# Kernel optimization log

Hardware: AMD Instinct MI355X
Metric: run time of the kernel (lower is better)

## Reference

```python
"""One inference step of a 1-layer hybrid streaming encoder (parallel retention + short gated conv, ConvFFN, DeepNorm post-LN, adaLN conditioning).

Inputs:
  x_prompt (BATCH, SEQ, D_MODEL), x_sample (DEC_BATCH, DEC_SEQ, D_MODEL)
  c_prompt (BATCH, D_MODEL), c_sample (DEC_BATCH, D_MODEL)  per-sequence conditioning
  state_retention (DEPTH, DEC_BATCH, N_RET_HEADS, RET_QK_DIM, RET_V_DIM)  retention matrix state
  state_shortconv (DEPTH, DEC_BATCH, CONV_K-1, CONV_WIDTH)  last conv-input rows of the gated conv mixer
  state_ffn_conv  (DEPTH, DEC_BATCH, FFN_CONV_K-1, D_FF)    last up-projected rows of the ConvFFN
  weights (leading DEPTH axis except the trunk-input LayerNorm)
Output tuple:
  (y_prompt (BATCH, SEQ, D_MODEL), y_sample (DEC_BATCH, DEC_SEQ, D_MODEL),
   ret_state_prompt (DEPTH, BATCH, H, dk, dv), conv_state_prompt (DEPTH, BATCH, 2, CONV_WIDTH),
   ffn_state_prompt (DEPTH, BATCH, 2, D_FF),
   ret_state_sample (DEPTH, DEC_BATCH, H, dk, dv), conv_state_sample (DEPTH, DEC_BATCH, 2, CONV_WIDTH),
   ffn_state_sample (DEPTH, DEC_BATCH, 2, D_FF))
"""
import jax, jax.numpy as jnp
from jax import lax
import numpy as np

D_MODEL = 1024
BATCH = 16
SEQ = 2048
DEPTH = 1
DEC_BATCH = 16
DEC_SEQ = 32
PAST_LEN = 2048

CHUNK = 64
N_RET_HEADS = 4
RET_QK_DIM = D_MODEL // N_RET_HEADS
RET_V_DIM = 2 * RET_QK_DIM
RET_QK_WIDTH = N_RET_HEADS * RET_QK_DIM
RET_V_WIDTH = N_RET_HEADS * RET_V_DIM
CONV_WIDTH = D_MODEL
CONV_K = 3
FFN_CONV_K = 3
D_FF = 2816
ROPE_BASE = 10000.0
LN_EPS = 1e-5
ALPHA = (2.0 * DEPTH) ** 0.25
BETA = (8.0 * DEPTH) ** -0.25
SPLIT_SIZES = (RET_QK_WIDTH, RET_QK_WIDTH, RET_V_WIDTH, RET_V_WIDTH,
               CONV_WIDTH, CONV_WIDTH, CONV_WIDTH, D_MODEL, D_MODEL)
SPLIT_POINTS = tuple(int(s) for s in np.cumsum(SPLIT_SIZES)[:-1])
N_IN = int(sum(SPLIT_SIZES))


def _layer_norm(x, g, b):
    xf = x.astype(jnp.float32)
    mu = jnp.mean(xf, axis=-1, keepdims=True)
    var = jnp.mean(jnp.square(xf - mu), axis=-1, keepdims=True)
    return ((xf - mu) * lax.rsqrt(var + LN_EPS)).astype(x.dtype) * g + b


def _head_norm(o):
    mu = jnp.mean(o, axis=-1, keepdims=True)
    var = jnp.mean(jnp.square(o - mu), axis=-1, keepdims=True)
    return (o - mu) * lax.rsqrt(var + LN_EPS)


def _rotary(x, pos):
    half = x.shape[-1] // 2
    inv_freq = ROPE_BASE ** (-jnp.arange(half, dtype=jnp.float32) / half)
    ang = pos.astype(jnp.float32)[:, None] * inv_freq[None, :]
    cos = jnp.cos(ang)[None, :, None, :]
    sin = jnp.sin(ang)[None, :, None, :]
    x1, x2 = x[..., 0::2], x[..., 1::2]
    return jnp.stack([x1 * cos - x2 * sin, x1 * sin + x2 * cos], axis=-1).reshape(x.shape)


def _ret_log_decay():
    return jnp.log1p(-jnp.exp2(-5.0 - jnp.arange(N_RET_HEADS, dtype=jnp.float32)))


def _retention_block(q, k, v, state, log_g):
    L = q.shape[1]
    idx = jnp.arange(L, dtype=jnp.float32)
    diff = idx[:, None] - idx[None, :]
    decay = jnp.where(diff >= 0.0, jnp.exp(log_g[:, None, None] * jnp.maximum(diff, 0.0)), 0.0)
    scores = jnp.einsum("bqhd,bkhd->bhqk", q, k) * decay[None]
    inner = jnp.einsum("bhqk,bkhe->bqhe", scores, v)
    q_dec = jnp.exp(log_g[None, :] * (idx[:, None] + 1.0))
    cross = jnp.einsum("bqhd,bhde->bqhe", q, state) * q_dec[None, :, :, None]
    k_dec = jnp.exp(log_g[None, :] * (L - 1.0 - idx[:, None]))
    new_state = (jnp.exp(log_g * L)[None, :, None, None] * state
                 + jnp.einsum("bkhd,bkhe->bhde", k * k_dec[None, :, :, None], v))
    return inner + cross, new_state


def _retention_prompt(q, k, v, log_g):
    B, L, H, dk = q.shape
    dv = v.shape[-1]
    nc = L // CHUNK

    def to_chunks(t):
        return jnp.swapaxes(t.reshape(B, nc, CHUNK, H, t.shape[-1]), 0, 1)

    def step(S, qkv):
        qc, kc, vc = qkv
        o, S = _retention_block(qc, kc, vc, S, log_g)
        return S, o

    s0 = jnp.zeros((B, H, dk, dv), jnp.float32)
    s_fin, o = lax.scan(step, s0, (to_chunks(q), to_chunks(k), to_chunks(v)))
    o = jnp.swapaxes(o, 0, 1).reshape(B, L, H, dv)
    return o, s_fin


def _causal_dwconv(u, hist, w, b):
    K = w.shape[0]
    L = u.shape[1]
    full = jnp.concatenate([hist.astype(u.dtype), u], axis=1)
    y = b + sum(full[:, j:j + L] * w[j] for j in range(K))
    return y, full[:, -(K - 1):]


def _token_mixer(h, pos, s_ret, conv_hist, w_in, w_o_ret, conv_w, conv_b, w_o_conv, w_out, b_out):
    B, L, _ = h.shape
    proj = h @ w_in
    q, k, v, g, b_gate, c_gate, x_in, gate_ret, gate_conv = jnp.split(proj, SPLIT_POINTS, axis=-1)
    qf = _rotary(q.reshape(B, L, N_RET_HEADS, RET_QK_DIM).astype(jnp.float32), pos)
    kf = _rotary(k.reshape(B, L, N_RET_HEADS, RET_QK_DIM).astype(jnp.float32), pos) * (RET_QK_DIM ** -0.5)
    vf = v.reshape(B, L, N_RET_HEADS, RET_V_DIM).astype(jnp.float32)
    log_g = _ret_log_decay()
    if s_ret is None:
        o, s_new = _retention_prompt(qf, kf, vf, log_g)
    else:
        o, s_new = _retention_block(qf, kf, vf, s_ret.astype(jnp.float32), log_g)
    o = _head_norm(o).reshape(B, L, RET_V_WIDTH).astype(h.dtype)
    y_ret = (jax.nn.silu(g) * o) @ w_o_ret
    u = c_gate * x_in
    if conv_hist is None:
        conv_hist = jnp.zeros((B, CONV_K - 1, CONV_WIDTH), u.dtype)
    conv_out, hist_new = _causal_dwconv(u, conv_hist, conv_w, conv_b)
    y_conv = (b_gate * conv_out) @ w_o_conv
    merged = jax.nn.sigmoid(gate_ret) * y_ret + jax.nn.sigmoid(gate_conv) * y_conv
    return merged @ w_out + b_out, s_new, hist_new


def _conv_ffn(h, hist, w_up, conv_w, conv_b, w_down, b_down):
    a, gb = jnp.split(h @ w_up, 2, axis=-1)
    if hist is None:
        hist = jnp.zeros((h.shape[0], FFN_CONV_K - 1, D_FF), a.dtype)
    a_conv, hist_new = _causal_dwconv(a, hist, conv_w, conv_b)
    return (jax.nn.gelu(a_conv, approximate=False) * gb) @ w_down + b_down, hist_new


def _trunk(x, c, pos, ret_state, conv_state, ffn_state, p):
    (ln_in_g, ln_in_b, w_mod, b_mod, w_in, w_o_ret, conv_w, conv_b, w_o_conv,
     w_out, b_out, ln1_g, ln1_b, w_up, ffn_conv_w, ffn_conv_b, w_down, b_down,
     ln2_g, ln2_b) = p
    x = _layer_norm(x, ln_in_g, ln_in_b)
    rets, convs, ffns = [], [], []
    for l in range(DEPTH):
        mod = (c @ w_mod[l] + b_mod[l])[:, None, :]
        sh_t, sc_t, g_t, sh_c, sc_c, g_c = jnp.split(mod, 6, axis=-1)
        h = x * (1.0 + sc_t) + sh_t
        mix, s_new, ch_new = _token_mixer(
            h, pos,
            None if ret_state is None else ret_state[l],
            None if conv_state is None else conv_state[l],
            w_in[l], w_o_ret[l], conv_w[l], conv_b[l], w_o_conv[l], w_out[l], b_out[l])
        x = _layer_norm(ALPHA * x + g_t * mix, ln1_g[l], ln1_b[l])
        h2 = x * (1.0 + sc_c) + sh_c
        ffn, fh_new = _conv_ffn(h2, None if ffn_state is None else ffn_state[l],
                                w_up[l], ffn_conv_w[l], ffn_conv_b[l], w_down[l], b_down[l])
        x = _layer_norm(ALPHA * x + g_c * ffn, ln2_g[l], ln2_b[l])
        rets.append(s_new)
        convs.append(ch_new)
        ffns.append(fh_new)
    return x, jnp.stack(rets), jnp.stack(convs), jnp.stack(ffns)


def setup_inputs(seed: int = 0) -> dict:
    key = jax.random.key(seed)
    ks = jax.random.split(key, 32)

    def nrm(k, shape, s):
        return jax.random.normal(k, shape, jnp.float32) * s

    D = D_MODEL
    col_scale = jnp.concatenate([
        jnp.ones((2 * RET_QK_WIDTH,), jnp.float32),
        jnp.full((RET_V_WIDTH,), BETA, jnp.float32),
        jnp.ones((N_IN - 2 * RET_QK_WIDTH - RET_V_WIDTH,), jnp.float32)])
    return {
        "x_prompt": nrm(ks[0], (BATCH, SEQ, D), 1.0),
        "x_sample": nrm(ks[1], (DEC_BATCH, DEC_SEQ, D), 1.0),
        "c_prompt": nrm(ks[2], (BATCH, D), 1.0),
        "c_sample": nrm(ks[3], (DEC_BATCH, D), 1.0),
        "state_retention": nrm(ks[4], (DEPTH, DEC_BATCH, N_RET_HEADS, RET_QK_DIM, RET_V_DIM), 0.1),
        "state_shortconv": nrm(ks[5], (DEPTH, DEC_BATCH, CONV_K - 1, CONV_WIDTH), 1.0),
        "state_ffn_conv": nrm(ks[6], (DEPTH, DEC_BATCH, FFN_CONV_K - 1, D_FF), 1.0),
        "ln_in_g": 1.0 + nrm(ks[7], (D,), 0.01),
        "ln_in_b": nrm(ks[8], (D,), 0.01),
        "w_mod": nrm(ks[9], (DEPTH, D, 6 * D), 0.5 * D ** -0.5),
        "b_mod": nrm(ks[10], (DEPTH, 6 * D), 0.01),
        "w_in": nrm(ks[11], (DEPTH, D, N_IN), D ** -0.5) * col_scale,
        "w_o_ret": nrm(ks[12], (DEPTH, RET_V_WIDTH, D), BETA * RET_V_WIDTH ** -0.5),
        "conv_w": nrm(ks[13], (DEPTH, CONV_K, CONV_WIDTH), CONV_K ** -0.5),
        "conv_b": nrm(ks[14], (DEPTH, CONV_WIDTH), 0.01),
        "w_o_conv": nrm(ks[15], (DEPTH, CONV_WIDTH, D), BETA * CONV_WIDTH ** -0.5),
        "w_out": nrm(ks[16], (DEPTH, D, D), BETA * D ** -0.5),
        "b_out": nrm(ks[17], (DEPTH, D), 0.01),
        "ln1_g": 1.0 + nrm(ks[18], (DEPTH, D), 0.01),
        "ln1_b": nrm(ks[19], (DEPTH, D), 0.01),
        "w_up": nrm(ks[20], (DEPTH, D, 2 * D_FF), D ** -0.5),
        "ffn_conv_w": nrm(ks[21], (DEPTH, FFN_CONV_K, D_FF), FFN_CONV_K ** -0.5),
        "ffn_conv_b": nrm(ks[22], (DEPTH, D_FF), 0.01),
        "w_down": nrm(ks[23], (DEPTH, D_FF, D), BETA * D_FF ** -0.5),
        "b_down": nrm(ks[24], (DEPTH, D), 0.01),
        "ln2_g": 1.0 + nrm(ks[25], (DEPTH, D), 0.01),
        "ln2_b": nrm(ks[26], (DEPTH, D), 0.01),
    }


def reference(x_prompt, x_sample, c_prompt, c_sample, state_retention, state_shortconv, state_ffn_conv,
              ln_in_g, ln_in_b, w_mod, b_mod, w_in, w_o_ret, conv_w, conv_b, w_o_conv, w_out, b_out,
              ln1_g, ln1_b, w_up, ffn_conv_w, ffn_conv_b, w_down, b_down, ln2_g, ln2_b):
    p = (ln_in_g, ln_in_b, w_mod, b_mod, w_in, w_o_ret, conv_w, conv_b, w_o_conv,
         w_out, b_out, ln1_g, ln1_b, w_up, ffn_conv_w, ffn_conv_b, w_down, b_down,
         ln2_g, ln2_b)
    pos_prompt = jnp.arange(x_prompt.shape[1], dtype=jnp.int32)
    pos_sample = PAST_LEN + jnp.arange(x_sample.shape[1], dtype=jnp.int32)
    y_prompt, ret_p, conv_p, ffn_p = _trunk(x_prompt, c_prompt, pos_prompt, None, None, None, p)
    y_sample, ret_s, conv_s, ffn_s = _trunk(x_sample, c_sample, pos_sample,
                                            state_retention, state_shortconv, state_ffn_conv, p)
    return (y_prompt, y_sample, ret_p, conv_p, ffn_p, ret_s, conv_s, ffn_s)
```

## Files before the change

kernel.hip:

```cpp
#include <hip/hip_runtime.h>
#include <hip/hip_cooperative_groups.h>
#include <cstdio>
#include <cstdint>
namespace cg = cooperative_groups;

#define LAS __attribute__((address_space(3)))
typedef unsigned short bf16_t;
typedef short bf16x8 __attribute__((ext_vector_type(8)));
typedef float f32x4 __attribute__((ext_vector_type(4)));
typedef float f32x2 __attribute__((ext_vector_type(2)));
typedef unsigned u32x4 __attribute__((ext_vector_type(4)));
typedef unsigned u32x2 __attribute__((ext_vector_type(2)));

constexpr int T_ALL = 33280, T_PROMPT = 32768, DM = 1024, DFF = 2816;
constexpr float LN_EPS = 1e-5f;
constexpr float ALPHA = 1.189207115002721f;
constexpr size_t S1 = (size_t)T_ALL * 1024 * 2;
constexpr size_t OFF_WIN = 0, OFF_WCAT = 23068672, OFF_WOUT = 29360128, OFF_WUP = 31457280, OFF_WDOWN = 42991616;
constexpr size_t OFF_MODP = 62914560  , OFF_MOD = 55050240, OFF_ROT = 55836672, OFF_LNST = 57966592, OFF_RST = 58232832;
constexpr size_t OFF_ACT = 62914560;
constexpr size_t OFF_ACAT = OFF_ACT, OFF_Q = OFF_ACT + 3 * S1, OFF_K = OFF_ACT + 4 * S1, OFF_G = OFF_ACT + 3 * S1, OFF_R = OFF_ACT + 3 * S1, OFF_SC = OFF_ACT + 4 * S1;
constexpr size_t OFF_U = OFF_ACT + 5 * S1, OFF_MERGED = OFF_ACT + 5 * S1, OFF_MS32 = OFF_ACT + 6 * S1, OFF_RS_S = OFF_MS32 + (size_t)12 * 512 * 1024 * 4;
constexpr size_t OFF_X1 = OFF_ACT, OFF_AU = OFF_ACT + S1, OFF_GBF = OFF_AU + (size_t)T_ALL * DFF * 2;
constexpr size_t WS_NEED = OFF_GBF + (size_t)T_ALL * DFF * 2;
// ... 207 lines not shown
#pragma unroll
                for (int ai = 0; ai < 2; ++ai)
#pragma unroll
                    for (int m = 0; m < 4; ++m) { const int row = row0 + ai * 128 + m * 16;
                        store8(U + (size_t)row * 1024 + colt + cl, acc[ai][0][m][0] * acc[ai][1][m][0], acc[ai][0][m][1] * acc[ai][1][m][1]); }
            }
        } else {
            rs_store(acc, row0, u.pn * 128 + cl, R, SC);
        }
    }
};
struct EpiMerged {
    static constexpr bool PERM = true; static constexpr int HOOK_T = 32;
    const bf16_t *R, *SC; bf16_t* O; float* MS32; const bf16_t *Rs, *SCs;
    __device__ __forceinline__ void mid(f32x4 (&acc)[2][2][4][2], const Unit& u, int wr, int wc, int fr, int fq) const {
        asm volatile("" : "+v"(fr), "+v"(fq));
        const int row0 = u.pm * 256 + wr * 64 + fr, col0 = u.pn * 256 + wc * 32 + 8 * fq;
#pragma unroll
        for (int ai = 0; ai < 2; ++ai)
#pragma unroll
            for (int m = 0; m < 4; ++m) { const int row = row0 + ai * 128 + m * 16;
#pragma unroll
                for (int bj = 0; bj < 2; ++bj) { const u32x4 w = *(const u32x4*)(R + (size_t)row * 1024 + col0 + bj * 128);
                    acc[ai][bj][m][0] *= (f32x4){bf_lo(w.x), bf_hi(w.x), bf_lo(w.y), bf_hi(w.y)}; acc[ai][bj][m][1] *= (f32x4){bf_lo(w.z), bf_hi(w.z), bf_lo(w.w), bf_hi(w.w)}; }
                asm volatile("" ::: "memory"); }
    }
    __device__ __forceinline__ void operator()(const f32x4 (&acc)[2][2][4][2], const Unit& u, int wr, int wc, int fr, int fq) const {
        asm volatile("" : "+v"(fr), "+v"(fq));
        const int row0 = u.pm * 256 + wr * 64 + fr, col0 = u.pn * 256 + wc * 32 + 8 * fq;
        if (u.nkt != 48) {
            const bool ret = u.kt0 < 32;
#pragma unroll
            for (int ai = 0; ai < 2; ++ai)
#pragma unroll
                for (int m = 0; m < 4; ++m) { const int row = row0 + ai * 128 + m * 16;
#pragma unroll
                    for (int bj = 0; bj < 2; ++bj) { const u32x4 w = *(const u32x4*)(SCs + (size_t)(row - T_PROMPT) * 1024 + col0 + bj * 128);
                        u32x4 rw = (u32x4){0x3f803f80u, 0x3f803f80u, 0x3f803f80u, 0x3f803f80u};
                        if (ret) rw = *(const u32x4*)(Rs + (size_t)(row - T_PROMPT) * 1024 + col0 + bj * 128);
                        float* dst = MS32 + (size_t)(u.kt0 >> 2) * (512 * 1024) + (size_t)(row - T_PROMPT) * 1024 + col0 + bj * 128;
                        const f32x4 g0 = (f32x4){bf_lo(w.x) * bf_lo(rw.x), bf_hi(w.x) * bf_hi(rw.x), bf_lo(w.y) * bf_lo(rw.y), bf_hi(w.y) * bf_hi(rw.y)};
                        const f32x4 g1 = (f32x4){bf_lo(w.z) * bf_lo(rw.z), bf_hi(w.z) * bf_hi(rw.z), bf_lo(w.w) * bf_lo(rw.w), bf_hi(w.w) * bf_hi(rw.w)};
                        *(f32x4*)dst = acc[ai][bj][m][0] * g0; *(f32x4*)(dst + 4) = acc[ai][bj][m][1] * g1; }
                    asm volatile("" ::: "memory"); }
            return;
        }
#pragma unroll
        for (int ai = 0; ai < 2; ++ai)
#pragma unroll
            for (int m = 0; m < 4; ++m) { const int row = row0 + ai * 128 + m * 16;
#pragma unroll
                for (int bj = 0; bj < 2; ++bj) { const u32x4 w = *(const u32x4*)(SC + (size_t)row * 1024 + col0 + bj * 128);
                    store8(O + (size_t)row * 1024 + col0 + bj * 128, acc[ai][bj][m][0] * (f32x4){bf_lo(w.x), bf_hi(w.x), bf_lo(w.y), bf_hi(w.y)},
                           acc[ai][bj][m][1] * (f32x4){bf_lo(w.z), bf_hi(w.z), bf_lo(w.w), bf_hi(w.w)}); }
                asm volatile("" ::: "memory"); }
    }
};
struct EpiOut {
    static constexpr bool PERM = false; static constexpr int HOOK_T = -1;
    const float *x_prompt, *x_sample, *lnst, *ln_g, *ln_b, *bias, *mod; float* Z; float* ZS;
    __device__ __forceinline__ void mid(f32x4 (&)[2][2][4][2], const Unit&, int, int, int, int) const {}
    __device__ __forceinline__ void operator()(const f32x4 (&acc)[2][2][4][2], const Unit& u, int wr, int wc, int fr, int fq) const {
        asm volatile("" : "+v"(fr), "+v"(fq));
        const int row0 = u.pm * 256 + wr * 64 + fr, col0 = u.pn * 256 + wc * 32 + 4 * fq;
#pragma unroll
        for (int ai = 0; ai < 2; ++ai)
#pragma unroll
            for (int m = 0; m < 4; ++m) { const int row = row0 + ai * 128 + m * 16; const int s = row_seq(row);
                const float* xr = row < T_PROMPT ? x_prompt + (size_t)row * 1024 : x_sample + (size_t)(row - T_PROMPT) * 1024;
                const float mu = lnst[2 * row], rstd = lnst[2 * row + 1];
                const float* gt = mod + (size_t)s * 6144 + 2048;
#pragma unroll
                for (int bj = 0; bj < 2; ++bj)
#pragma unroll
                    for (int n = 0; n < 2; ++n) { const int c = col0 + bj * 128 + n * 16;
                        const f32x4 xv = *(const f32x4*)(xr + c), gv = *(const f32x4*)(ln_g + c), bv = *(const f32x4*)(ln_b + c), bo = *(const f32x4*)(bias + c), gg = *(const f32x4*)(gt + c);
                        const f32x4 xl = (xv - mu) * rstd * gv + bv;
                        if (u.nkt != 16) { f32x4 v = gg * acc[ai][bj][m][n]; if (u.kt0 == 0) v += xl * ALPHA + gg * bo;
                            *(f32x4*)(ZS + (size_t)(u.kt0 >> 2) * (512 * 1024) + (size_t)(row - T_PROMPT) * 1024 + c) = v; }
                        else *(f32x4*)(Z + (size_t)row * 1024 + c) = xl * ALPHA + gg * (acc[ai][bj][m][n] + bo); }
                asm volatile("" ::: "memory"); }
    }
};
struct EpiUp {
    static constexpr bool PERM = true; static constexpr int HOOK_T = -1;
    bf16_t *AU, *GB;
    __device__ __forceinline__ void mid(f32x4 (&)[2][2][4][2], const Unit&, int, int, int, int) const {}
    __device__ __forceinline__ void operator()(const f32x4 (&acc)[2][2][4][2], const Unit& u, int wr, int wc, int fr, int fq) const {
        asm volatile("" : "+v"(fr), "+v"(fq));
        const int row0 = u.pm * 256 + wr * 64 + fr; const int cl = wc * 32 + 8 * fq;
        bf16_t* base = (u.pn < 11) ? AU + u.pn * 256 : GB + (u.pn - 11) * 256;
#pragma unroll
        for (int ai = 0; ai < 2; ++ai)
#pragma unroll
            for (int m = 0; m < 4; ++m) { const int row = row0 + ai * 128 + m * 16;
#pragma unroll
                for (int bj = 0; bj < 2; ++bj) store8(base + (size_t)row * DFF + bj * 128 + cl, acc[ai][bj][m][0], acc[ai][bj][m][1]); }
    }
};
struct EpiDown {
    static constexpr bool PERM = false; static constexpr int HOOK_T = -1;
    const bf16_t* X1; const float *bias, *mod; float* Z; float* ZS;
    __device__ __forceinline__ void mid(f32x4 (&)[2][2][4][2], const Unit&, int, int, int, int) const {}
    __device__ __forceinline__ void operator()(const f32x4 (&acc)[2][2][4][2], const Unit& u, int wr, int wc, int fr, int fq) const {
        asm volatile("" : "+v"(fr), "+v"(fq));
        const int row0 = u.pm * 256 + wr * 64 + fr, col0 = u.pn * 256 + wc * 32 + 4 * fq;
#pragma unroll
        for (int ai = 0; ai < 2; ++ai)
#pragma unroll
            for (int m = 0; m < 4; ++m) { const int row = row0 + ai * 128 + m * 16; const int s = row_seq(row);
                const float* gc = mod + (size_t)s * 6144 + 5120;
#pragma unroll
                for (int bj = 0; bj < 2; ++bj)
#pragma unroll
                    for (int n = 0; n < 2; ++n) { const int c = col0 + bj * 128 + n * 16;
                        const u32x2 xw = *(const u32x2*)(X1 + (size_t)row * 1024 + c); const f32x4 bo = *(const f32x4*)(bias + c), gg = *(const f32x4*)(gc + c);
                        const f32x4 x1 = (f32x4){bf_lo(xw.x), bf_hi(xw.x), bf_lo(xw.y), bf_hi(xw.y)};
                        if (u.nkt != 44) { f32x4 v = gg * acc[ai][bj][m][n]; if (u.kt0 == 0) v += x1 * ALPHA + gg * bo;
                            *(f32x4*)(ZS + (size_t)(u.kt0 >> 2) * (512 * 1024) + (size_t)(row - T_PROMPT) * 1024 + c) = v; }
                        else *(f32x4*)(Z + (size_t)row * 1024 + c) = x1 * ALPHA + gg * (acc[ai][bj][m][n] + bo); }
                asm volatile("" ::: "memory"); }
    }
};

__device__ __forceinline__ int win_src_col(int n) {
    if (n < 4096) return n;
    if (n < 4352) return 6144 + (n - 4096);
    if (n < 6400) return 4096 + (n - 4352);
    if (n < 7168) return 6144 + 256 + (n - 6400);
    const int base = n < 9216 ? 7168 : 9216; const int r = n - base, p = r >> 8, w = r & 255;
    return w < 128 ? base + 128 * p + w : base + 1024 + 128 * p + (w - 128);
}
__device__ __forceinline__ void transpose_item(const float* W, int N, int k0, int nsrc0, bf16_t* WT, int ldk, int drow0, int kofs, LAS float* scr, int lane) {
    float tv[32];
#pragma unroll
    for (int i = 0; i < 32; ++i) tv[i] = W[(size_t)(k0 + 2 * i + (lane >> 5)) * N + nsrc0 + (lane & 31)];
#pragma unroll
    for (int i = 0; i < 32; ++i) scr[(2 * i + (lane >> 5)) * 33 + (lane & 31)] = tv[i];
    asm volatile("s_waitcnt lgkmcnt(0)" ::: "memory");
    const int c = lane & 7;
#pragma unroll
    for (int j = 0; j < 4; ++j) { const int n = (lane >> 3) + 8 * j; const LAS float* s = scr + (8 * c) * 33 + n;
        u32x4 o; o.x = cvt_pk_bf16(s[0 * 33], s[1 * 33]); o.y = cvt_pk_bf16(s[2 * 33], s[3 * 33]); o.z = cvt_pk_bf16(s[4 * 33], s[5 * 33]); o.w = cvt_pk_bf16(s[6 * 33], s[7 * 33]);
        *(u32x4*)(WT + (size_t)(drow0 + n) * ldk + kofs + k0 + 8 * c) = o; }
    asm volatile("s_waitcnt lgkmcnt(0)" ::: "memory");
}
__device__ __forceinline__ void phase0(const Params& p, LAS unsigned char* lds) {
    const int tid = threadIdx.x, wave = __builtin_amdgcn_readfirstlane(tid >> 6), lane = tid & 63;
    const int gw = blockIdx.x * 8 + wave, NGW = gridDim.x * 8;
    unsigned char* ws = p.ws;
    LAS float* scr = (LAS float*)(lds + wave * 8704);
    float* modp = (float*)(ws + OFF_MODP);
    constexpr int I_MOD = 1536, I_IN = 16 * 352, I_ORET = 32 * 32, I_OCONV = 16 * 32, I_OUT = 16 * 32, I_UP = 16 * 176, I_DOWN = 44 * 32;
    constexpr int NITEMS = I_MOD + I_IN + I_ORET + I_OCONV + I_OUT + I_UP + I_DOWN;
    for (int it = gw; it < NITEMS; it += NGW) {
        int r = it;
        if (r < I_MOD) {
            const int cgp = r % 96, kc = r / 96, n = cgp * 64 + lane, kb = kc * 64;
            float a[32];
#pragma unroll
            for (int s = 0; s < 32; ++s) a[s] = 0.f;
#pragma unroll 1
            for (int kq = 0; kq < 64; kq += 16) {
                float w[16];
#pragma unroll
                for (int j = 0; j < 16; ++j) w[j] = p.w_mod[(size_t)(kb + kq + j) * 6144 + n];
#pragma unroll
                for (int k = 0; k < 16; k += 4) {
#pragma unroll
                    for (int s = 0; s < 32; ++s) { const float* cp = (s < 16 ? p.c_prompt + s * 1024 : p.c_sample + (s - 16) * 1024) + kb + kq + k; const f32x4 cv = *(const f32x4*)cp;
                        a[s] += cv[0] * w[k] + cv[1] * w[k + 1] + cv[2] * w[k + 2] + cv[3] * w[k + 3]; }
                }
            }
// ... 255 lines not shown
                const float mu = s1 * (1.0f / 512.0f); const float var = fmaxf(s2 * (1.0f / 512.0f) - mu * mu, 0.f); const float rstd = 1.0f / sqrtf(var + LN_EPS);
                u32x4 r;
#pragma unroll
                for (int q = 0; q < 4; ++q) { const float g0 = bf_lo(gv[i][q]), g1 = bf_hi(gv[i][q]);
                    const float a0 = g0 * sigmoidf_(g0) * ((bf_lo(ov[i][q]) - mu) * rstd), a1 = g1 * sigmoidf_(g1) * ((bf_hi(ov[i][q]) - mu) * rstd);
                    r[q] = cvt_pk_bf16(a0, a1); }
                if (row < r1 && !dry) *(u32x4*)(ACAT + (size_t)row * 3072 + col) = r; }
        }
    } else {
        const int c = 8 * (cc - 256);
        float cb[8], w0[8], w1[8], w2[8], um1[8], um2[8];
#pragma unroll
        for (int e = 0; e < 8; ++e) { cb[e] = p.conv_b[c + e]; w0[e] = p.conv_w[c + e]; w1[e] = p.conv_w[1024 + c + e]; w2[e] = p.conv_w[2048 + c + e]; um1[e] = 0.f; um2[e] = 0.f; }
        { const int row = r0; const bool samp = row >= T_PROMPT; const int t = samp ? ((row - T_PROMPT) & 31) : (row & 2047); const int bl = samp ? ((row - T_PROMPT) >> 5) : (row >> 11);
          if (t >= 1) unpack8(*(const u32x4*)(U + (size_t)(row - 1) * 1024 + c), um1);
          if (t >= 2) unpack8(*(const u32x4*)(U + (size_t)(row - 2) * 1024 + c), um2);
          else if (t == 1 && samp) {
#pragma unroll
              for (int e = 0; e < 8; ++e) um2[e] = p.state_conv[((size_t)bl * 2 + 1) * 1024 + c + e]; } }
        for (int rb = r0; rb < r1; rb += 4) {
            u32x4 bg[4], uv[4];
#pragma unroll
            for (int i = 0; i < 4; ++i) { const int row = min(rb + i, r1 - 1);
                bg[i] = *(const u32x4*)(ACAT + (size_t)row * 3072 + 2048 + c); uv[i] = *(const u32x4*)(U + (size_t)row * 1024 + c); }
#pragma unroll
            for (int i = 0; i < 4; ++i) { const int row = rb + i;
                if (row < r1) {
                    const bool samp = row >= T_PROMPT; const int t = samp ? ((row - T_PROMPT) & 31) : (row & 2047); const int L = samp ? 32 : 2048; const int bl = samp ? ((row - T_PROMPT) >> 5) : (row >> 11);
                    if (t == 0) {
#pragma unroll
                        for (int e = 0; e < 8; ++e) { um1[e] = samp ? p.state_conv[((size_t)bl * 2 + 1) * 1024 + c + e] : 0.f; um2[e] = samp ? p.state_conv[((size_t)bl * 2) * 1024 + c + e] : 0.f; } }
                    float uc[8], bgf[8], res[8]; unpack8(uv[i], uc); unpack8(bg[i], bgf);
#pragma unroll
                    for (int e = 0; e < 8; ++e) { res[e] = bgf[e] * (cb[e] + w0[e] * um2[e] + w1[e] * um1[e] + w2[e] * uc[e]); um2[e] = um1[e]; um1[e] = uc[e]; }
                    if (!dry) { u32x4 r; r.x = cvt_pk_bf16(res[0], res[1]); r.y = cvt_pk_bf16(res[2], res[3]); r.z = cvt_pk_bf16(res[4], res[5]); r.w = cvt_pk_bf16(res[6], res[7]);
                        *(u32x4*)(ACAT + (size_t)row * 3072 + 2048 + c) = r;
                        if (t >= L - 2) { float* so = p.out + (samp ? OUT_CONVS : OUT_CONVP) + ((size_t)bl * 2 + (t - (L - 2))) * 1024 + c;
                            *(f32x4*)so = (f32x4){uc[0], uc[1], uc[2], uc[3]}; *(f32x4*)(so + 4) = (f32x4){uc[4], uc[5], uc[6], uc[7]}; } }
                } }
        }
    }
}

__device__ __forceinline__ void phase_ln1(const Params& p, const bool dry) {
    const int tid = threadIdx.x, wave = tid >> 6, lane = tid & 63;
    unsigned char* ws = p.ws;
    const float* mod = (const float*)(ws + OFF_MOD); bf16_t* X1 = (bf16_t*)(ws + OFF_X1);
    for (int rowb = (blockIdx.x * 8 + wave) * 4; rowb < T_ALL; rowb += gridDim.x * 32) {
        const int s = row_seq(rowb);
        f32x4 v[4][4]; float rstd[4];
#pragma unroll
        for (int rr = 0; rr < 4; ++rr)
#pragma unroll
            for (int j = 0; j < 4; ++j) {
                if (rowb < T_PROMPT) v[rr][j] = ((const f32x4*)(p.out + (size_t)(rowb + rr) * 1024))[lane + 64 * j];
                else { const float* zs = (const float*)(ws + OFF_MS32) + (size_t)(rowb + rr - T_PROMPT) * 1024;
                    v[rr][j] = (((const f32x4*)zs)[lane + 64 * j] + ((const f32x4*)(zs + 512 * 1024))[lane + 64 * j]) + (((const f32x4*)(zs + 2 * 512 * 1024))[lane + 64 * j] + ((const f32x4*)(zs + 3 * 512 * 1024))[lane + 64 * j]); } }
#pragma unroll
        for (int rr = 0; rr < 4; ++rr) { float sm = 0.f;
#pragma unroll
            for (int j = 0; j < 4; ++j) sm += (v[rr][j][0] + v[rr][j][1]) + (v[rr][j][2] + v[rr][j][3]);
            const float mean = wave_sum(sm) * (1.0f / 1024.0f); float s2 = 0.f;
#pragma unroll
            for (int j = 0; j < 4; ++j) { v[rr][j] = v[rr][j] - mean; s2 += (v[rr][j][0] * v[rr][j][0] + v[rr][j][1] * v[rr][j][1]) + (v[rr][j][2] * v[rr][j][2] + v[rr][j][3] * v[rr][j][3]); }
            rstd[rr] = 1.0f / sqrtf(wave_sum(s2) * (1.0f / 1024.0f) + LN_EPS); }
#pragma unroll
        for (int j = 0; j < 4; ++j) { const int c = 4 * (lane + 64 * j);
            const f32x4 gv = *(const f32x4*)(p.ln1_g + c), bv = *(const f32x4*)(p.ln1_b + c);
            const f32x4 sh = *(const f32x4*)(mod + (size_t)s * 6144 + 3072 + c), sc = *(const f32x4*)(mod + (size_t)s * 6144 + 4096 + c);
#pragma unroll
            for (int rr = 0; rr < 4; ++rr) { const int row = rowb + rr;
                const f32x4 x1 = v[rr][j] * rstd[rr] * gv + bv; const f32x4 hh = x1 * (sc + 1.0f) + sh;
                u32x2 w; w.x = cvt_pk_bf16(x1[0], x1[1]); w.y = cvt_pk_bf16(x1[2], x1[3]);
                u32x2 w2; w2.x = cvt_pk_bf16(hh[0], hh[1]); w2.y = cvt_pk_bf16(hh[2], hh[3]);
                if (!dry) { *(u32x2*)(X1 + (size_t)row * 1024 + c) = w; *(u32x2*)((bf16_t*)p.out + (size_t)row * 2048 + c) = w2; } } }
    }
}

__device__ __forceinline__ void phase_ffn_elem(const Params& p, const bool dry) {
    unsigned char* ws = p.ws;
    const bf16_t* AU = (const bf16_t*)(ws + OFF_AU); bf16_t* GBF = (bf16_t*)(ws + OFF_GBF);
    const int gt = blockIdx.x * 512 + threadIdx.x; const int NS = (gridDim.x * 512) / 352; const int stream = gt / 352, cc = gt % 352;
    if (stream >= NS) return;
    const int rows_per = (T_ALL + NS - 1) / NS; const int r0 = stream * rows_per; const int r1 = min(r0 + rows_per, T_ALL);
    if (r0 >= r1) return;
    const int c = 8 * cc;
    float cb[8], w0[8], w1[8], w2[8], am1[8], am2[8];
#pragma unroll
    for (int e = 0; e < 8; ++e) { cb[e] = p.ffn_conv_b[c + e]; w0[e] = p.ffn_conv_w[c + e]; w1[e] = p.ffn_conv_w[DFF + c + e]; w2[e] = p.ffn_conv_w[2 * DFF + c + e]; am1[e] = 0.f; am2[e] = 0.f; }
    { const int row = r0; const bool samp = row >= T_PROMPT; const int t = samp ? ((row - T_PROMPT) & 31) : (row & 2047); const int bl = samp ? ((row - T_PROMPT) >> 5) : (row >> 11);
      if (t >= 1) unpack8(*(const u32x4*)(AU + (size_t)(row - 1) * DFF + c), am1);
      if (t >= 2) unpack8(*(const u32x4*)(AU + (size_t)(row - 2) * DFF + c), am2);
      else if (t == 1 && samp) {
#pragma unroll
          for (int e = 0; e < 8; ++e) am2[e] = p.state_ffn[((size_t)bl * 2 + 1) * DFF + c + e]; } }
    for (int rb = r0; rb < r1; rb += 4) {
        u32x4 av[4], gv[4];
#pragma unroll
        for (int i = 0; i < 4; ++i) { const int row = min(rb + i, r1 - 1);
            av[i] = *(const u32x4*)(AU + (size_t)row * DFF + c); gv[i] = *(const u32x4*)(GBF + (size_t)row * DFF + c); }
#pragma unroll
        for (int i = 0; i < 4; ++i) { const int row = rb + i;
            if (row < r1) {
                const bool samp = row >= T_PROMPT; const int t = samp ? ((row - T_PROMPT) & 31) : (row & 2047); const int L = samp ? 32 : 2048; const int bl = samp ? ((row - T_PROMPT) >> 5) : (row >> 11);
                if (t == 0) {
#pragma unroll
                    for (int e = 0; e < 8; ++e) { am1[e] = samp ? p.state_ffn[((size_t)bl * 2 + 1) * DFF + c + e] : 0.f; am2[e] = samp ? p.state_ffn[((size_t)bl * 2) * DFF + c + e] : 0.f; } }
                float ac[8], gf[8], res[8]; unpack8(av[i], ac); unpack8(gv[i], gf);
#pragma unroll
                for (int e = 0; e < 8; ++e) { res[e] = gelu_f(cb[e] + w0[e] * am2[e] + w1[e] * am1[e] + w2[e] * ac[e]) * gf[e]; am2[e] = am1[e]; am1[e] = ac[e]; }
                if (!dry) { u32x4 r; r.x = cvt_pk_bf16(res[0], res[1]); r.y = cvt_pk_bf16(res[2], res[3]); r.z = cvt_pk_bf16(res[4], res[5]); r.w = cvt_pk_bf16(res[6], res[7]);
                    *(u32x4*)(GBF + (size_t)row * DFF + c) = r;
                    if (t >= L - 2) { float* so = p.out + (samp ? OUT_FFNS : OUT_FFNP) + ((size_t)bl * 2 + (t - (L - 2))) * DFF + c;
                        *(f32x4*)so = (f32x4){ac[0], ac[1], ac[2], ac[3]}; *(f32x4*)(so + 4) = (f32x4){ac[4], ac[5], ac[6], ac[7]}; } }
            } }
    }
}

__device__ __forceinline__ void phase_ln2(const Params& p, const bool dry) {
    const int tid = threadIdx.x, wave = tid >> 6, lane = tid & 63;
    for (int rowb = (blockIdx.x * 8 + wave) * 4; rowb < T_ALL; rowb += gridDim.x * 32) {
        f32x4 v[4][4]; float rstd[4];
#pragma unroll
        for (int rr = 0; rr < 4; ++rr)
#pragma unroll
            for (int j = 0; j < 4; ++j) {
                if (rowb < T_PROMPT) v[rr][j] = ((const f32x4*)(p.out + (size_t)(rowb + rr) * 1024))[lane + 64 * j];
                else { const float* zs = (const float*)(p.ws + OFF_AU) + (size_t)(rowb + rr - T_PROMPT) * 1024; f32x4 a = ((const f32x4*)zs)[lane + 64 * j];
#pragma unroll
                    for (int k = 1; k < 11; ++k) a += ((const f32x4*)(zs + (size_t)k * 512 * 1024))[lane + 64 * j];
                    v[rr][j] = a; } }
#pragma unroll
        for (int rr = 0; rr < 4; ++rr) { float sm = 0.f;
#pragma unroll
            for (int j = 0; j < 4; ++j) sm += (v[rr][j][0] + v[rr][j][1]) + (v[rr][j][2] + v[rr][j][3]);
            const float mean = wave_sum(sm) * (1.0f / 1024.0f); float s2 = 0.f;
#pragma unroll
            for (int j = 0; j < 4; ++j) { v[rr][j] = v[rr][j] - mean; s2 += (v[rr][j][0] * v[rr][j][0] + v[rr][j][1] * v[rr][j][1]) + (v[rr][j][2] * v[rr][j][2] + v[rr][j][3] * v[rr][j][3]); }
            rstd[rr] = 1.0f / sqrtf(wave_sum(s2) * (1.0f / 1024.0f) + LN_EPS); }
#pragma unroll
        for (int j = 0; j < 4; ++j) { const int c = 4 * (lane + 64 * j);
            const f32x4 gv = *(const f32x4*)(p.ln2_g + c), bv = *(const f32x4*)(p.ln2_b + c);
#pragma unroll
            for (int rr = 0; rr < 4; ++rr) if (!dry) ((f32x4*)(p.out + (size_t)(rowb + rr) * 1024))[lane + 64 * j] = v[rr][j] * rstd[rr] * gv + bv; }
    }
}

#define XB_TMO      128
#define XB_XCNT(j)  (256  + 64 * (j))
#define XB_XSUB(j)  (1280 + 64 * (j))
#define XB_XGEN(j)  (2304 + 64 * (j))
#define XB_TOP      3328
#define XB_TOPGEN   3392
#define XCD_BAR_WORDS 3456
#define XB_SPIN_CAP (1u << 22)
__device__ __forceinline__ unsigned xb_ld(unsigned* p)              { return __hip_atomic_load(p, __ATOMIC_RELAXED, __HIP_MEMORY_SCOPE_AGENT); }
__device__ __forceinline__ unsigned xb_add(unsigned* p, unsigned v) { return __hip_atomic_fetch_add(p, v, __ATOMIC_RELAXED, __HIP_MEMORY_SCOPE_AGENT); }
__device__ __forceinline__ unsigned xb_xcc_id() { return (unsigned)__builtin_amdgcn_s_getreg((3 << 11) | 20) & 0xFu; }
#define XB_SPIN(cond, bar) do { unsigned _sp = 0; while (cond) { __builtin_amdgcn_s_sleep(1); \
    if ((++_sp & 255u) == 0u) { if (xb_ld(&(bar)[XB_TMO])) break; if (_sp > XB_SPIN_CAP) { atomicAdd(&(bar)[XB_TMO], 1u); break; } } } } while (0)
struct XcdBarrier { unsigned* bar; unsigned x; volatile LAS unsigned* st; };
__device__ __forceinline__ XcdBarrier xcd_barrier_post(unsigned* bar, volatile LAS unsigned* st) {
    XcdBarrier b; b.bar = bar; b.x = xb_xcc_id(); b.st = st;
    if (threadIdx.x == 0) (void)xb_add(&bar[XB_XCNT(b.x)], 1u);
    return b;
}
__device__ __forceinline__ void xcd_barrier_complete(unsigned* bar, unsigned x, unsigned& nloc, unsigned& nx) {
    const unsigned G = gridDim.x * gridDim.y * gridDim.z;
    unsigned sum, cnt, mine, sp = 0u;
    for (;;) {
        sum = 0u; cnt = 0u; mine = 0u;
#pragma unroll
        for (unsigned j = 0; j < 16; ++j) { const unsigned c = xb_ld(&bar[XB_XCNT(j)]); sum += c; cnt += (c > 0u) ? 1u : 0u; mine = (j == x) ? c : mine; }
        if (sum == G) break;
        __builtin_amdgcn_s_sleep(1);
        if ((++sp & 255u) == 0u) { if (xb_ld(&bar[XB_TMO])) break; if (sp > XB_SPIN_CAP) { atomicAdd(&bar[XB_TMO], 1u); break; } }
    }
    nloc = mine > 0u ? mine : 1u; nx = cnt > 0u ? cnt : 1u;
}
__device__ __forceinline__ void xcd_barrier(const XcdBarrier& b) {
    asm volatile("s_waitcnt vmcnt(0)" ::: "memory");
    __syncthreads();
    if (threadIdx.x == 0) {
        unsigned* bar = b.bar;
        __builtin_amdgcn_s_waitcnt(0);
        unsigned nloc = b.st[0], nx = b.st[1];
        if (nloc == 0u) { xcd_barrier_complete(bar, b.x, nloc, nx); b.st[0] = nloc; b.st[1] = nx; }
        const unsigned old = xb_add(&bar[XB_XSUB(b.x)], 1u);
        const unsigned gen = old / nloc;
        if (old + 1u == (gen + 1u) * nloc) {
            __builtin_amdgcn_fence(__ATOMIC_RELEASE, "agent");
            asm volatile("s_waitcnt vmcnt(0)" ::: "memory");
            const unsigned og = xb_add(&bar[XB_TOP], 1u);
            const unsigned tg = og / nx;
            if (og + 1u == (tg + 1u) * nx) xb_add(&bar[XB_TOPGEN], 1u);
            else XB_SPIN(xb_ld(&bar[XB_TOPGEN]) == tg, bar);
            __builtin_amdgcn_fence(__ATOMIC_ACQUIRE, "agent");
            xb_add(&bar[XB_XGEN(b.x)], 1u);
            asm volatile("s_waitcnt vmcnt(0)" ::: "memory");
        } else {
            XB_SPIN(xb_ld(&bar[XB_XGEN(b.x)]) == gen, bar);
            __builtin_amdgcn_fence(__ATOMIC_ACQUIRE, "agent");
            asm volatile("s_waitcnt vmcnt(0)" ::: "memory");
        }
    }
    __syncthreads();
}

constexpr int NPHASES = 14;
#ifndef REP_MASK
#define REP_MASK 0
#endif
#ifndef PH_MASK
#define PH_MASK 0xFFFF
#endif
#define PH_ON(k) ((PH_MASK >> (k)) & 1)
__global__ void __launch_bounds__(512, 2) mega_fwd(Params p) {
    extern __shared__ __attribute__((aligned(16))) unsigned char shm[];
    LAS unsigned char* lds = (LAS unsigned char*)shm;
    cg::grid_group grid = cg::this_grid();
    unsigned char* ws = p.ws;
    if (threadIdx.x < 4) ((LAS unsigned*)(lds + LDS_BAR_OFF))[threadIdx.x] = 0u;
    __syncthreads();
    const XcdBarrier xbar = xcd_barrier_post((unsigned*)(ws + OFF_BAR), (volatile LAS unsigned*)(lds + LDS_BAR_OFF));
    const int G = gridDim.x, c = blockIdx.x;
    const int lo = p.ph_lo, hi = p.ph_hi;
#define PH_SYNC(k) do { if ((k) + 1 < hi) { if (lo > 1000) grid.sync(); else xcd_barrier(xbar); } } while (0)
    if (lo <= 0 && 0 < hi) { if constexpr (PH_ON(0)) { for (int rep = (p.rep_mask >> 0) & 1; rep >= 0; --rep) phase0(p, lds); } PH_SYNC(0); }
    if (lo <= 1 && 1 < hi) { if constexpr (PH_ON(1)) { for (int rep = (p.rep_mask >> 1) & 1; rep >= 0; --rep) phase1(p, lds); } PH_SYNC(1); }
    if (lo <= 2 && 2 < hi) { if constexpr (PH_ON(2)) { { pg8::Gemm g{(const bf16_t*)p.out, (const bf16_t*)(ws + OFF_WIN), T_ALL, 17 * 256, 1024, 1024}; pg8::StaticOrder S; S.init(g.M, g.N, G, c, g.K);
            EpiIn<0> E{(bf16_t*)(ws + OFF_Q), (bf16_t*)(ws + OFF_K), (bf16_t*)(ws + OFF_ACAT), nullptr, nullptr, nullptr, nullptr, (const float*)(ws + OFF_ROT)};
            S.total = S.nwg << ((p.rep_mask >> 2) & 1); pg8::gemm_phase(lds, g, S, E); } } PH_SYNC(2); }
    if (lo <= 3 && 3 < hi) { if constexpr (PH_ON(3)) { for (int rep = (p.rep_mask >> 3) & 1; rep >= 0; --rep) phase_retention(p, lds, rep > 0); } PH_SYNC(3); }
    if (lo <= 4 && 4 < hi) { if constexpr (PH_ON(4)) { { pg8::Gemm g{(const bf16_t*)p.out, (const bf16_t*)(ws + OFF_WIN) + (size_t)17 * 256 * 1024, T_ALL, 19 * 256, 1024, 1024}; pg8::StaticOrder S; S.init(g.M, g.N, G, c, g.K);
            EpiIn<1> E{nullptr, nullptr, (bf16_t*)(ws + OFF_ACAT), (bf16_t*)(ws + OFF_G), (bf16_t*)(ws + OFF_U), (bf16_t*)(ws + OFF_RS_S), (bf16_t*)(ws + OFF_RS_S) + 512 * 1024, nullptr};
            S.add_extra(128, 2, 19, 8); pg8::gemm_phase(lds, g, S, E); } } PH_SYNC(4); }
    if (lo <= 5 && 5 < hi) { if constexpr (PH_ON(5)) { for (int rep = (p.rep_mask >> 5) & 1; rep >= 0; --rep) phase_mix_elem(p, rep > 0); } PH_SYNC(5); }
    if (lo <= 6 && 6 < hi) { if constexpr (PH_ON(6)) { { pg8::Gemm g{(const bf16_t*)p.out, (const bf16_t*)(ws + OFF_WIN) + (size_t)36 * 256 * 1024, T_PROMPT, 8 * 256, 1024, 1024}; pg8::StaticOrder S; S.init(g.M, g.N, G, c, g.K);
            EpiIn<2> E{nullptr, nullptr, nullptr, nullptr, nullptr, (bf16_t*)(ws + OFF_R), (bf16_t*)(ws + OFF_SC), nullptr};
            S.total = S.nwg << ((p.rep_mask >> 6) & 1); pg8::gemm_phase(lds, g, S, E); } } PH_SYNC(6); }
    if (lo <= 7 && 7 < hi) { if constexpr (PH_ON(7)) { { pg8::Gemm g{(const bf16_t*)(ws + OFF_ACAT), (const bf16_t*)(ws + OFF_WCAT), T_ALL, 1024, 3072, 3072}; pg8::StaticOrder S; S.init(g.M, g.N, G, c, g.K);
            EpiMerged E{(const bf16_t*)(ws + OFF_R), (const bf16_t*)(ws + OFF_SC), (bf16_t*)(ws + OFF_MERGED), (float*)(ws + OFF_MS32), (const bf16_t*)(ws + OFF_RS_S), (const bf16_t*)(ws + OFF_RS_S) + 512 * 1024};
            S.split_tail(2, 4); pg8::gemm_phase(lds, g, S, E); }
            xcd_barrier(xbar);
            { const float* ms = (const float*)(ws + OFF_MS32); bf16_t* mo = (bf16_t*)(ws + OFF_MERGED) + (size_t)T_PROMPT * 1024;
              for (int i = blockIdx.x * 512 + threadIdx.x; i < 512 * 1024 / 4; i += gridDim.x * 512) { f32x4 v = ((const f32x4*)ms)[i];
#pragma unroll
                  for (int k = 1; k < 12; ++k) v += ((const f32x4*)(ms + (size_t)k * 512 * 1024))[i];
                  u32x2 w; w.x = cvt_pk_bf16(v[0], v[1]); w.y = cvt_pk_bf16(v[2], v[3]); ((u32x2*)mo)[i] = w; } } } PH_SYNC(7); }
    if (lo <= 8 && 8 < hi) { if constexpr (PH_ON(8)) { { pg8::Gemm g{(const bf16_t*)(ws + OFF_MERGED), (const bf16_t*)(ws + OFF_WOUT), T_ALL, 1024, 1024, 1024}; pg8::StaticOrder S; S.init(g.M, g.N, G, c, g.K);
            EpiOut E{p.x_prompt, p.x_sample, (const float*)(ws + OFF_LNST), p.ln_in_g, p.ln_in_b, p.b_out, (const float*)(ws + OFF_MOD), p.out, (float*)(ws + OFF_MS32)};
            S.split_tail(2, 4); pg8::gemm_phase(lds, g, S, E); } } PH_SYNC(8); }
    if (lo <= 9 && 9 < hi) { if constexpr (PH_ON(9)) { for (int rep = (p.rep_mask >> 9) & 1; rep >= 0; --rep) phase_ln1(p, rep > 0); } PH_SYNC(9); }
    if (lo <= 10 && 10 < hi) { if constexpr (PH_ON(10)) { { pg8::Gemm g{(const bf16_t*)p.out, (const bf16_t*)(ws + OFF_WUP), T_ALL, 5632, 1024, 2048}; pg8::StaticOrder S; S.init(g.M, g.N, G, c, g.K);
            EpiUp E{(bf16_t*)(ws + OFF_AU), (bf16_t*)(ws + OFF_GBF)};
            S.total = S.nwg << ((p.rep_mask >> 10) & 1); pg8::gemm_phase(lds, g, S, E); } } PH_SYNC(10); }
    if (lo <= 11 && 11 < hi) { if constexpr (PH_ON(11)) { for (int rep = (p.rep_mask >> 11) & 1; rep >= 0; --rep) phase_ffn_elem(p, rep > 0); } PH_SYNC(11); }
    if (lo <= 12 && 12 < hi) { if constexpr (PH_ON(12)) { { pg8::Gemm g{(const bf16_t*)(ws + OFF_GBF), (const bf16_t*)(ws + OFF_WDOWN), T_ALL, 1024, DFF, DFF}; pg8::StaticOrder S; S.init(g.M, g.N, G, c, g.K);
            EpiDown E{(const bf16_t*)(ws + OFF_X1), p.b_down, (const float*)(ws + OFF_MOD), p.out, (float*)(ws + OFF_AU)};
            S.split_tail(2, 4); pg8::gemm_phase(lds, g, S, E); } } PH_SYNC(12); }
    if (lo <= 13 && 13 < hi) { if constexpr (PH_ON(13)) { for (int rep = (p.rep_mask >> 13) & 1; rep >= 0; --rep) phase_ln2(p, rep > 0); } PH_SYNC(13); }
}

extern "C" void kernel_launch(void* const* d_in, const int* in_sizes, int n_in, void* d_out, int out_size, void* d_ws, size_t ws_size, hipStream_t stream) {
    static int grid = 0;
    if (grid == 0) {
        if (n_in != 27 || ws_size < WS_NEED) { fprintf(stderr, "kernel_launch: n_in %d ws %zu (need %zu)\n", n_in, ws_size, (size_t)WS_NEED); grid = -1; return; }
        int dev = 0, cus = 0, per_cu = 0;
        hipGetDevice(&dev); hipDeviceGetAttribute(&cus, hipDeviceAttributeMultiprocessorCount, dev);
        if (hipFuncSetAttribute((const void*)mega_fwd, hipFuncAttributeMaxDynamicSharedMemorySize, LDS_BYTES) != hipSuccess) { fprintf(stderr, "hipFuncSetAttribute failed\n"); grid = -1; return; }
        if (hipOccupancyMaxActiveBlocksPerMultiprocessor(&per_cu, (const void*)mega_fwd, 512, LDS_BYTES) != hipSuccess || per_cu < 1) { fprintf(stderr, "occupancy query: %d\n", per_cu); per_cu = 1; }
        (void)hipGetLastError();
        grid = cus * 1;
    }
    if (grid < 0) return;
    Params p{};
    const float** f = (const float**)&p;
    for (int i = 0; i < 27; ++i) f[i] = (const float*)d_in[i];
    p.out = (float*)d_out; p.ws = (unsigned char*)d_ws; p.ph_lo = 0; p.ph_hi = NPHASES; p.rep_mask = REP_MASK; p.pad = 0;
    if (hipMemsetAsync((char*)d_ws + OFF_BAR, 0, XCD_BAR_WORDS * 4, stream) != hipSuccess) { fprintf(stderr, "memset failed\n"); return; }
    void* args[] = {&p};
    hipError_t e = hipLaunchCooperativeKernel((const void*)mega_fwd, dim3(grid), dim3(512), args, LDS_BYTES, stream);
    if (e != hipSuccess) fprintf(stderr, "cooperative launch failed: %s (grid %d)\n", hipGetErrorString(e), grid);
}
```

Baseline: 2.502 ms.

## Split-K the up-projection tail and fold partial sums into the ConvFFN pass

The up-projection GEMM now uses split_tail so the sample tail tiles are split along K. Those partial fp32 tiles are written into slab scratch inside the output buffer. The ConvFFN elementwise phase sums the four partials on the fly for sample rows instead of reading bf16 AU/GB. It also reweights its row partitioning so each sample row costs six prompt rows. The aim is to fill idle CUs during the GEMM tail, at the cost of extra fp32 partial traffic and heavier reads in the elementwise phase.

```diff
diff --git a/kernel.hip b/kernel.hip
--- a/kernel.hip
+++ b/kernel.hip
@@ -313,13 +313,29 @@
                 asm volatile("" ::: "memory"); }
     }
 };
+__device__ __forceinline__ float* up_slab(float* ybase, int kp, int r, int pn) { const int sidx = (kp * 512 + r) * 22 + pn; return (float*)((char*)ybase + (size_t)(sidx >> 1) * 4096 + 2048 + (sidx & 1) * 1024); }
+__device__ __forceinline__ u32x4 up_slab_sum8(const float* ybase, int r, int pn, int col) {
+    f32x4 a = (f32x4){0.f, 0.f, 0.f, 0.f}, b = a;
+#pragma unroll
+    for (int kp = 0; kp < 4; ++kp) { const float* sp = up_slab((float*)ybase, kp, r, pn) + col; a += *(const f32x4*)sp; b += *(const f32x4*)(sp + 4); }
+    u32x4 w; w.x = cvt_pk_bf16(a[0], a[1]); w.y = cvt_pk_bf16(a[2], a[3]); w.z = cvt_pk_bf16(b[0], b[1]); w.w = cvt_pk_bf16(b[2], b[3]); return w;
+}
 struct EpiUp {
     static constexpr bool PERM = true; static constexpr int HOOK_T = -1;
-    bf16_t *AU, *GB;
+    bf16_t *AU, *GB; float* YB;
     __device__ __forceinline__ void mid(f32x4 (&)[2][2][4][2], const Unit&, int, int, int, int) const {}
     __device__ __forceinline__ void operator()(const f32x4 (&acc)[2][2][4][2], const Unit& u, int wr, int wc, int fr, int fq) const {
         asm volatile("" : "+v"(fr), "+v"(fq));
         const int row0 = u.pm * 256 + wr * 64 + fr; const int cl = wc * 32 + 8 * fq;
+        if (u.nkt != 16) {
+#pragma unroll
+            for (int ai = 0; ai < 2; ++ai)
+#pragma unroll
+                for (int m = 0; m < 4; ++m) { const int r = row0 + ai * 128 + m * 16 - T_PROMPT; float* sp = up_slab(YB, u.kt0 >> 2, r, u.pn);
+#pragma unroll
+                    for (int bj = 0; bj < 2; ++bj) { *(f32x4*)(sp + bj * 128 + cl) = acc[ai][bj][m][0]; *(f32x4*)(sp + bj * 128 + cl + 4) = acc[ai][bj][m][1]; } }
+            return;
+        }
         bf16_t* base = (u.pn < 11) ? AU + u.pn * 256 : GB + (u.pn - 11) * 256;
 #pragma unroll
         for (int ai = 0; ai < 2; ++ai)
@@ -741,39 +757,43 @@
     const bf16_t* AU = (const bf16_t*)(ws + OFF_AU); bf16_t* GBF = (bf16_t*)(ws + OFF_GBF);
     const int gt = blockIdx.x * 512 + threadIdx.x; const int NS = (gridDim.x * 512) / 352; const int stream = gt / 352, cc = gt % 352;
     if (stream >= NS) return;
-    const int rows_per = (T_ALL + NS - 1) / NS; const int r0 = stream * rows_per; const int r1 = min(r0 + rows_per, T_ALL);
+    constexpr int UNITS = T_PROMPT + 6 * (T_ALL - T_PROMPT);
+    const int u0 = (int)(((long)stream * UNITS) / NS), u1 = (int)(((long)(stream + 1) * UNITS) / NS);
+    const int r0 = u0 <= T_PROMPT ? u0 : T_PROMPT + (u0 - T_PROMPT + 5) / 6, r1 = u1 <= T_PROMPT ? u1 : T_PROMPT + (u1 - T_PROMPT + 5) / 6;
     if (r0 >= r1) return;
     const int c = 8 * cc;
     float cb[8], w0[8], w1[8], w2[8], am1[8], am2[8];
 #pragma unroll
     for (int e = 0; e < 8; ++e) { cb[e] = p.ffn_conv_b[c + e]; w0[e] = p.ffn_conv_w[c + e]; w1[e] = p.ffn_conv_w[DFF + c + e]; w2[e] = p.ffn_conv_w[2 * DFF + c + e]; am1[e] = 0.f; am2[e] = 0.f; }
     { const int row = r0; const bool samp = row >= T_PROMPT; const int t = samp ? ((row - T_PROMPT) & 31) : (row & 2047); const int bl = samp ? ((row - T_PROMPT) >> 5) : (row >> 11);
-      if (t >= 1) unpack8(*(const u32x4*)(AU + (size_t)(row - 1) * DFF + c), am1);
-      if (t >= 2) unpack8(*(const u32x4*)(AU + (size_t)(row - 2) * DFF + c), am2);
+      if (t >= 1) unpack8(samp ? up_slab_sum8(p.out, row - 1 - T_PROMPT, c >> 8, c & 255) : *(const u32x4*)(AU + (size_t)(row - 1) * DFF + c), am1);
+      if (t >= 2) unpack8(samp ? up_slab_sum8(p.out, row - 2 - T_PROMPT, c >> 8, c & 255) : *(const u32x4*)(AU + (size_t)(row - 2) * DFF + c), am2);
       else if (t == 1 && samp) {
 #pragma unroll
           for (int e = 0; e < 8; ++e) am2[e] = p.state_ffn[((size_t)bl * 2 + 1) * DFF + c + e]; } }
-    for (int rb = r0; rb < r1; rb += 4) {
-        u32x4 av[4], gv[4];
-#pragma unroll
-        for (int i = 0; i < 4; ++i) { const int row = min(rb + i, r1 - 1);
-            av[i] = *(const u32x4*)(AU + (size_t)row * DFF + c); gv[i] = *(const u32x4*)(GBF + (size_t)row * DFF + c); }
-#pragma unroll
-        for (int i = 0; i < 4; ++i) { const int row = rb + i;
-            if (row < r1) {
-                const bool samp = row >= T_PROMPT; const int t = samp ? ((row - T_PROMPT) & 31) : (row & 2047); const int L = samp ? 32 : 2048; const int bl = samp ? ((row - T_PROMPT) >> 5) : (row >> 11);
-                if (t == 0) {
-#pragma unroll
-                    for (int e = 0; e < 8; ++e) { am1[e] = samp ? p.state_ffn[((size_t)bl * 2 + 1) * DFF + c + e] : 0.f; am2[e] = samp ? p.state_ffn[((size_t)bl * 2) * DFF + c + e] : 0.f; } }
-                float ac[8], gf[8], res[8]; unpack8(av[i], ac); unpack8(gv[i], gf);
-#pragma unroll
-                for (int e = 0; e < 8; ++e) { res[e] = gelu_f(cb[e] + w0[e] * am2[e] + w1[e] * am1[e] + w2[e] * ac[e]) * gf[e]; am2[e] = am1[e]; am1[e] = ac[e]; }
-                if (!dry) { u32x4 r; r.x = cvt_pk_bf16(res[0], res[1]); r.y = cvt_pk_bf16(res[2], res[3]); r.z = cvt_pk_bf16(res[4], res[5]); r.w = cvt_pk_bf16(res[6], res[7]);
-                    *(u32x4*)(GBF + (size_t)row * DFF + c) = r;
-                    if (t >= L - 2) { float* so = p.out + (samp ? OUT_FFNS : OUT_FFNP) + ((size_t)bl * 2 + (t - (L - 2))) * DFF + c;
-                        *(f32x4*)so = (f32x4){ac[0], ac[1], ac[2], ac[3]}; *(f32x4*)(so + 4) = (f32x4){ac[4], ac[5], ac[6], ac[7]}; } }
-            } }
-    }
+#define FFN_GROUP(REND, LOADS) \
+    for (; rb < (REND); rb += 4) { \
+        u32x4 av[4], gv[4]; \
+        _Pragma("unroll") for (int i = 0; i < 4; ++i) { const int row = min(rb + i, (REND) - 1); LOADS } \
+        _Pragma("unroll") for (int i = 0; i < 4; ++i) { const int row = rb + i; \
+            if (row < (REND)) { \
+                const bool samp = row >= T_PROMPT; const int t = samp ? ((row - T_PROMPT) & 31) : (row & 2047); const int L = samp ? 32 : 2048; const int bl = samp ? ((row - T_PROMPT) >> 5) : (row >> 11); \
+                if (t == 0) { \
+                    _Pragma("unroll") for (int e = 0; e < 8; ++e) { am1[e] = samp ? p.state_ffn[((size_t)bl * 2 + 1) * DFF + c + e] : 0.f; am2[e] = samp ? p.state_ffn[((size_t)bl * 2) * DFF + c + e] : 0.f; } } \
+                float ac[8], gf[8], res[8]; unpack8(av[i], ac); unpack8(gv[i], gf); \
+                _Pragma("unroll") for (int e = 0; e < 8; ++e) { res[e] = gelu_f(cb[e] + w0[e] * am2[e] + w1[e] * am1[e] + w2[e] * ac[e]) * gf[e]; am2[e] = am1[e]; am1[e] = ac[e]; } \
+                if (!dry) { u32x4 r; r.x = cvt_pk_bf16(res[0], res[1]); r.y = cvt_pk_bf16(res[2], res[3]); r.z = cvt_pk_bf16(res[4], res[5]); r.w = cvt_pk_bf16(res[6], res[7]); \
+                    *(u32x4*)(GBF + (size_t)row * DFF + c) = r; \
+                    if (t >= L - 2) { float* so = p.out + (samp ? OUT_FFNS : OUT_FFNP) + ((size_t)bl * 2 + (t - (L - 2))) * DFF + c; \
+                        *(f32x4*)so = (f32x4){ac[0], ac[1], ac[2], ac[3]}; *(f32x4*)(so + 4) = (f32x4){ac[4], ac[5], ac[6], ac[7]}; } } \
+            } } \
+    }
+    int rb = r0;
+    { const int rp = min(r1, T_PROMPT);
+      FFN_GROUP(rp, av[i] = *(const u32x4*)(AU + (size_t)row * DFF + c); gv[i] = *(const u32x4*)(GBF + (size_t)row * DFF + c);) }
+    rb = max(r0, T_PROMPT);
+    FFN_GROUP(r1, av[i] = up_slab_sum8(p.out, row - T_PROMPT, c >> 8, c & 255); gv[i] = up_slab_sum8(p.out, row - T_PROMPT, 11 + (c >> 8), c & 255);)
+#undef FFN_GROUP
 }
 
 __device__ __forceinline__ void phase_ln2(const Params& p, const bool dry) {
@@ -912,8 +932,8 @@
             S.split_tail(2, 4); pg8::gemm_phase(lds, g, S, E); } } PH_SYNC(8); }
     if (lo <= 9 && 9 < hi) { if constexpr (PH_ON(9)) { for (int rep = (p.rep_mask >> 9) & 1; rep >= 0; --rep) phase_ln1(p, rep > 0); } PH_SYNC(9); }
     if (lo <= 10 && 10 < hi) { if constexpr (PH_ON(10)) { { pg8::Gemm g{(const bf16_t*)p.out, (const bf16_t*)(ws + OFF_WUP), T_ALL, 5632, 1024, 2048}; pg8::StaticOrder S; S.init(g.M, g.N, G, c, g.K);
-            EpiUp E{(bf16_t*)(ws + OFF_AU), (bf16_t*)(ws + OFF_GBF)};
-            S.total = S.nwg << ((p.rep_mask >> 10) & 1); pg8::gemm_phase(lds, g, S, E); } } PH_SYNC(10); }
+            EpiUp E{(bf16_t*)(ws + OFF_AU), (bf16_t*)(ws + OFF_GBF), p.out};
+            S.split_tail(2, 4); pg8::gemm_phase(lds, g, S, E); } } PH_SYNC(10); }
     if (lo <= 11 && 11 < hi) { if constexpr (PH_ON(11)) { for (int rep = (p.rep_mask >> 11) & 1; rep >= 0; --rep) phase_ffn_elem(p, rep > 0); } PH_SYNC(11); }
     if (lo <= 12 && 12 < hi) { if constexpr (PH_ON(12)) { { pg8::Gemm g{(const bf16_t*)(ws + OFF_GBF), (const bf16_t*)(ws + OFF_WDOWN), T_ALL, 1024, DFF, DFF}; pg8::StaticOrder S; S.init(g.M, g.N, G, c, g.K);
             EpiDown E{(const bf16_t*)(ws + OFF_X1), p.b_down, (const float*)(ws + OFF_MOD), p.out, (float*)(ws + OFF_AU)};
```

New measurement: 2.489 ms. Within noise of the previous version (-0.5%).
